# Kernel optimization log

Hardware: AMD Instinct MI355X
Metric: run time of the kernel (lower is better)

The kernel has to match this reference:

```python
"""Hybrid diffusion / flow-matching backbone: 2 interleaved layers over latent tokens with a context prefix.

Layer i uses token mixer (i mod 2): 0 = differential attention (Diff-Transformer) with 2-D axial rotary
positions on the latent grid; 1 = FNet-style Fourier mixing over 8 channel groups. Every layer is followed
by a dense SwiGLU FFN. Every sub-layer uses sandwich RMSNorm (pre and post) with adaLN shift/scale/gate from
SiLU(c) (latent tokens) or SiLU(c_ctx) (context tokens) through the layer's linear map.
Context tokens share the trunk weights, read only context tokens, carry no position; latent queries attend
in one softmax to all latent keys plus all context keys.

Inputs:  x (BATCH, SEQ, D_MODEL), c (BATCH, D_MODEL), ctx (BATCH, CTX_LEN, D_MODEL), c_ctx (D_MODEL,), weights.
Output:  latent stream (BATCH, SEQ, D_MODEL).
"""
import math
import jax, jax.numpy as jnp
from jax import lax

D_MODEL = 2048
BATCH = 4
SEQ = 4096
DEPTH = 2

GRID_W = 64
CTX_LEN = 256
N_MIXERS = 2
N_ATTN_LAYERS = (DEPTH + N_MIXERS - 1) // N_MIXERS
N_FOURIER_LAYERS = DEPTH // N_MIXERS
HEAD_DIM = 64
VALUE_DIM = 2 * HEAD_DIM
N_HEADS = D_MODEL // VALUE_DIM
Q_WIDTH = N_HEADS * 2 * HEAD_DIM
ATTN_WIDTH = N_HEADS * VALUE_DIM
ATTN_SCALE = HEAD_DIM ** -0.5
Q_BLOCK = 128
ROPE_THETA = 10000.0
ROPE_FREQS = HEAD_DIM // 4
FOURIER_GROUPS = 8
FOURIER_WIDTH = D_MODEL
FOURIER_GROUP_DIM = FOURIER_WIDTH // FOURIER_GROUPS
FFN_HIDDEN = ((8 * D_MODEL // 3 + 255) // 256) * 256
RMS_EPS = 1e-6


def rms_norm(x, g):
    xf = x.astype(jnp.float32)
    y = xf * lax.rsqrt(jnp.mean(xf * xf, axis=-1, keepdims=True) + RMS_EPS)
    return (y * g.astype(jnp.float32)).astype(x.dtype)


def ada_params(cond, w_mod, b_mod):
    m = jax.nn.silu(cond) @ w_mod + b_mod
    return jnp.split(m[..., None, :], 6, axis=-1)


def modulate(h, shift, scale):
    return h * (1.0 + scale) + shift


def axial_rope_tables(n_tokens):
    rows_count = n_tokens // GRID_W
    row = jnp.repeat(jnp.arange(rows_count), GRID_W)
    col = jnp.tile(jnp.arange(GRID_W), rows_count)
    inv_freq = ROPE_THETA ** (-jnp.arange(ROPE_FREQS, dtype=jnp.float32) / ROPE_FREQS)
    ang = jnp.stack([row[:, None] * inv_freq, col[:, None] * inv_freq], axis=1)
    return jnp.cos(ang), jnp.sin(ang)


def apply_axial_rope(x, cos, sin):
    xs = x.reshape(x.shape[:-1] + (2, 2, ROPE_FREQS))
    xa, xb = xs[..., 0, :], xs[..., 1, :]
    c = cos[None, :, None, None].astype(x.dtype)
    s = sin[None, :, None, None].astype(x.dtype)
    out = jnp.stack([xa * c - xb * s, xb * c + xa * s], axis=-2)
    return out.reshape(x.shape)


def diff_attention(h_lat, h_ctx, w_qkv, w_o, lam, subln_g, lambda_init, cos, sin, with_ctx_queries):
    B, N, _ = h_lat.shape
    Lc = h_ctx.shape[1]
    lf = lam.astype(jnp.float32)
    lam_full = jnp.exp(jnp.sum(lf[0] * lf[1])) - jnp.exp(jnp.sum(lf[2] * lf[3])) + lambda_init

    q_l, k_l, v_l = jnp.split(h_lat @ w_qkv, [Q_WIDTH, 2 * Q_WIDTH], axis=-1)
    q_l = apply_axial_rope(q_l.reshape(B, N, N_HEADS, 2, HEAD_DIM), cos, sin)
    k_l = apply_axial_rope(k_l.reshape(B, N, N_HEADS, 2, HEAD_DIM), cos, sin)
    v_l = v_l.reshape(B, N, N_HEADS, VALUE_DIM)
    k_c, v_c = jnp.split(h_ctx @ w_qkv[:, Q_WIDTH:], 2, axis=-1)
    k_c = k_c.reshape(B, Lc, N_HEADS, 2, HEAD_DIM)
    v_c = v_c.reshape(B, Lc, N_HEADS, VALUE_DIM)
    k_all = jnp.concatenate([k_l, k_c], axis=1)
    v_all = jnp.concatenate([v_l, v_c], axis=1)

    def attend(q, k, v):
        s = jnp.einsum('bqhcd,bkhcd->bhcqk', q, k).astype(jnp.float32) * ATTN_SCALE
        p = jax.nn.softmax(s, axis=-1)
        a = (p[:, :, 0] - lam_full * p[:, :, 1]).astype(v.dtype)
        o = jnp.einsum('bhqk,bkhe->bqhe', a, v)
        o = rms_norm(o, subln_g) * (1.0 - lambda_init)
        return o.reshape(o.shape[0], o.shape[1], ATTN_WIDTH)

    n_blocks = N // Q_BLOCK
    q_blocks = q_l.reshape(B, n_blocks, Q_BLOCK, N_HEADS, 2, HEAD_DIM).swapaxes(0, 1)
    o_l = lax.map(lambda qb: attend(qb, k_all, v_all), q_blocks)
    y_l = o_l.swapaxes(0, 1).reshape(B, N, ATTN_WIDTH) @ w_o
    y_c = None
    if with_ctx_queries:
        q_c = (h_ctx @ w_qkv[:, :Q_WIDTH]).reshape(B, Lc, N_HEADS, 2, HEAD_DIM)
        y_c = attend(q_c, k_c, v_c) @ w_o
    return y_l, y_c


def fourier_mix(h, w_in, w_out):
    B, N, _ = h.shape
    u = (h @ w_in).reshape(B, N, FOURIER_GROUPS, FOURIER_GROUP_DIM).astype(jnp.float32)
    f = jnp.fft.fft2(u, axes=(1, 3), norm='ortho').real
    return f.astype(h.dtype).reshape(B, N, FOURIER_WIDTH) @ w_out


def swiglu(h, w_gu, w_down):
    g, u = jnp.split(h @ w_gu, 2, axis=-1)
    return (jax.nn.silu(g) * u) @ w_down


def setup_inputs(seed: int = 0) -> dict:
    key = jax.random.key(seed)
    ks = jax.random.split(key, 16)
    nrm = jax.random.normal
    D = D_MODEL
    return {
        'x': nrm(ks[0], (BATCH, SEQ, D), jnp.float32),
        'c': nrm(ks[1], (BATCH, D), jnp.float32),
        'ctx': nrm(ks[2], (BATCH, CTX_LEN, D), jnp.float32),
        'c_ctx': nrm(ks[3], (D,), jnp.float32),
        'mod_w': nrm(ks[4], (DEPTH, D, 6 * D), jnp.float32) * (0.5 * D ** -0.5),
        'mod_b': 0.01 * nrm(ks[5], (DEPTH, 6 * D), jnp.float32),
        'norm_g': 1.0 + 0.05 * nrm(ks[6], (DEPTH, 4, D), jnp.float32),
        'ffn_w_gu': nrm(ks[7], (DEPTH, D, 2 * FFN_HIDDEN), jnp.float32) * D ** -0.5,
        'ffn_w_down': nrm(ks[8], (DEPTH, FFN_HIDDEN, D), jnp.float32) * FFN_HIDDEN ** -0.5,
        'attn_w_qkv': nrm(ks[9], (N_ATTN_LAYERS, D, 2 * Q_WIDTH + ATTN_WIDTH), jnp.float32) * D ** -0.5,
        'attn_w_o': nrm(ks[10], (N_ATTN_LAYERS, ATTN_WIDTH, D), jnp.float32) * ATTN_WIDTH ** -0.5,
        'attn_lambda': 0.1 * nrm(ks[11], (N_ATTN_LAYERS, 4, HEAD_DIM), jnp.float32),
        'attn_subln_g': 1.0 + 0.05 * nrm(ks[12], (N_ATTN_LAYERS, VALUE_DIM), jnp.float32),
        'four_w_in': nrm(ks[13], (N_FOURIER_LAYERS, D, FOURIER_WIDTH), jnp.float32) * D ** -0.5,
        'four_w_out': nrm(ks[14], (N_FOURIER_LAYERS, FOURIER_WIDTH, D), jnp.float32) * FOURIER_WIDTH ** -0.5,
    }


def reference(x, c, ctx, c_ctx, mod_w, mod_b, norm_g, ffn_w_gu, ffn_w_down, attn_w_qkv, attn_w_o,
              attn_lambda, attn_subln_g, four_w_in, four_w_out):
    n_tokens = x.shape[1]
    cos, sin = axial_rope_tables(n_tokens)
    x_c = ctx
    last_ctx_reader = max(i for i in range(DEPTH) if i % N_MIXERS == 0)
    for i in range(DEPTH):
        j = i // N_MIXERS
        is_attn = (i % N_MIXERS) == 0
        ctx_update = i < last_ctx_reader
        need_h_c = ctx_update or (is_attn and i <= last_ctx_reader)
        g = norm_g[i]
        sh1, sc1, gt1, sh2, sc2, gt2 = ada_params(c, mod_w[i], mod_b[i])
        h_l = modulate(rms_norm(x, g[0]), sh1, sc1)
        if need_h_c:
            csh1, csc1, cgt1, csh2, csc2, cgt2 = ada_params(c_ctx, mod_w[i], mod_b[i])
            h_c = modulate(rms_norm(x_c, g[0]), csh1, csc1)
        if is_attn:
            lambda_init = 0.8 - 0.6 * math.exp(-0.3 * i)
            y_l, y_c = diff_attention(h_l, h_c, attn_w_qkv[j], attn_w_o[j], attn_lambda[j], attn_subln_g[j],
                                      lambda_init, cos, sin, ctx_update)
        else:
            y_l = fourier_mix(h_l, four_w_in[j], four_w_out[j])
            y_c = fourier_mix(h_c, four_w_in[j], four_w_out[j]) if ctx_update else None
        x = x + gt1 * rms_norm(y_l, g[1])
        x = x + gt2 * rms_norm(swiglu(modulate(rms_norm(x, g[2]), sh2, sc2), ffn_w_gu[i], ffn_w_down[i]), g[3])
        if ctx_update:
            x_c = x_c + cgt1 * rms_norm(y_c, g[1])
            x_c = x_c + cgt2 * rms_norm(swiglu(modulate(rms_norm(x_c, g[2]), csh2, csc2), ffn_w_gu[i], ffn_w_down[i]), g[3])
    return x
```

## Files before the change

### kernel.hip

```cpp
#include <hip/hip_runtime.h>
#include <hip/hip_cooperative_groups.h>
#include <cstdio>
#include <cstdint>
namespace cg = cooperative_groups;

#define LAS __attribute__((address_space(3)))
typedef unsigned short bf16_t;
typedef short bf16x8 __attribute__((ext_vector_type(8)));
typedef short s16x4 __attribute__((ext_vector_type(4)));
typedef float f32x4 __attribute__((ext_vector_type(4)));
typedef float f32x2 __attribute__((ext_vector_type(2)));
typedef float f32x16 __attribute__((ext_vector_type(16)));
typedef unsigned u32x4 __attribute__((ext_vector_type(4)));
typedef unsigned u32x2 __attribute__((ext_vector_type(2)));

constexpr int D = 2048, NB = 4, SEQ = 4096, M = NB * SEQ, LC = 256, MC = NB * LC, MT = M + MC;
constexpr int NH = 16, HD = 64, VD = 128, NQKV = 6144, FF = 5632, NGU = 2 * FF, SK = SEQ + LC;
constexpr float RMS_EPS = 1e-6f;
constexpr float QSCALE = 0.125f * 1.4426950408889634f;

constexpr size_t MiB = 1u << 20;
constexpr size_t WS_ADA = 1 * MiB;
constexpr size_t WS_ROPE = 1 * MiB + 768 * 1024;
constexpr size_t WS_D1 = 2 * MiB;
// ... 276 lines not shown
                    } else dst = V + ((size_t)((b * NH + h) * SK + tok)) * VD + wc * 32 + 8 * fq;
                    u32x4 w; w.x = cvt_pk_bf16(v0[0], v0[1]); w.y = cvt_pk_bf16(v0[2], v0[3]); w.z = cvt_pk_bf16(v1[0], v1[1]); w.w = cvt_pk_bf16(v1[2], v1[3]);
                    *(u32x4*)dst = w;
                }
            }
    }
};
}

namespace att {
constexpr int NT = SK / 64;
constexpr int PD = 3, NS = PD + 1;
constexpr int KSL = 16384, VSL = 16384;
constexpr int KR = 0, VR = NS * KSL;
constexpr int XCH = 0, OST = 65536, SUBG = 132 * 1024, LAMO = SUBG + 512;
static_assert(VR + NS * VSL <= SUBG, "attention rings overlap the constants");
constexpr float THR = 8.f;
__device__ __forceinline__ float xmax(float v) { auto rr = __builtin_amdgcn_permlane32_swap(__float_as_uint(v), __float_as_uint(v), false, false); return fmaxf(__uint_as_float(rr[0]), __uint_as_float(rr[1])); }
__device__ __forceinline__ float xsum(float v) { auto rr = __builtin_amdgcn_permlane32_swap(__float_as_uint(v), __float_as_uint(v), false, false); return __uint_as_float(rr[0]) + __uint_as_float(rr[1]); }
#define MX3(a, b, c) __builtin_fmaxf(__builtin_fmaxf((a), (b)), (c))

__device__ __forceinline__ void attn_unit(int b, int h, int qb, const bf16_t* Q, const bf16_t* K, const bf16_t* V, bf16_t* O, LAS unsigned char* lds) {
    int tid = threadIdx.x; asm volatile("" : "+v"(tid));
    const int lane = tid & 63, r32 = lane & 31, hi = lane >> 5; const int wid = __builtin_amdgcn_readfirstlane(tid >> 6);
    const int cm = wid >> 2, wq = wid & 3;
    const bf16_t* Qp = Q + ((size_t)(((b * NH + h) * 2 + cm) * SEQ + qb * 128 + wq * 32 + r32)) * HD + hi * 8;
    const int kkey = tid >> 3;
    const bf16_t* K0g = K + ((size_t)((b * NH + h) * 2) * SK) * HD + (size_t)kkey * HD + (((tid & 7) ^ ((kkey >> 1) & 7)) * 8);
    const bf16_t* K1g = K0g + (size_t)SK * HD;
    const bf16_t* Vg0 = V + (size_t)((b * NH + h) * SK) * VD + (size_t)((((tid >> 6) & 3) * 16) + ((tid >> 2) & 15)) * VD + (tid >> 8) * 32 + (tid & 3) * 8;
    const bf16_t* Vg1 = Vg0 + 64;
    const unsigned wbase = (unsigned)wid * 1024u;
    const unsigned lds_base = (unsigned)(size_t)lds;
#define GLDS16(gsrc, ldsoff) do { unsigned keep_; const unsigned dst_ = (unsigned)__builtin_amdgcn_readfirstlane((int)(lds_base + (ldsoff))); \
        asm volatile("s_mov_b32 %0, m0\n\ts_mov_b32 m0, %2\n\ts_nop 0\n\tglobal_load_lds_dwordx4 %1, off\n\ts_mov_b32 m0, %0" : "=&s"(keep_) : "v"(gsrc), "s"(dst_) : "memory"); } while (0)
#define ATT_DMAK(t, sl) do { const size_t ko_ = (size_t)(t) * 64 * HD; \
        GLDS16(K0g + ko_, KR + (sl) * KSL + wbase); GLDS16(K1g + ko_, KR + (sl) * KSL + 8192 + wbase); } while (0)
#define ATT_DMAV(t, sl) do { const size_t vo_ = (size_t)(t) * 64 * VD; \
        GLDS16(Vg0 + vo_, VR + (sl) * VSL + wbase); GLDS16(Vg1 + vo_, VR + (sl) * VSL + 8192 + wbase); } while (0)
#define ATT_WAITBAR(N) do { asm volatile("s_waitcnt vmcnt(%0)" :: "n"(N) : "memory"); __builtin_amdgcn_s_barrier(); } while (0)
    ATT_DMAK(0, 0);
#pragma unroll
    for (int j = 0; j < PD; ++j) { ATT_DMAV(j, j); ATT_DMAK(j + 1, j + 1); }
    bf16x8 qr[4];
#pragma unroll
    for (int d0 = 0; d0 < 4; ++d0) qr[d0] = *(const bf16x8*)(Qp + d0 * 16);
    f32x16 o[4];
#pragma unroll
    for (int e = 0; e < 4; ++e) o[e] = (f32x16){};
    float mrun = -1e30f, lsum = 0.f;
    int kro4[4];
#pragma unroll
    for (int d0 = 0; d0 < 4; ++d0) kro4[d0] = cm * 8192 + r32 * 128 + (((2 * d0 + hi) ^ ((r32 >> 1) & 7)) * 16);
    const int vro = VR + ((lane >> 4) & 1) * 32 + (lane & 3) * 8 + (4 * hi + ((lane & 15) >> 2)) * 64;
#define ATT_QK(P0, P1, so) do { P0 = (f32x16){}; P1 = (f32x16){}; _Pragma("unroll") for (int d0 = 0; d0 < 4; ++d0) { \
        const bf16x8 k0_ = *(const LAS bf16x8*)(lds + (so) + kro4[d0]); const bf16x8 k1_ = *(const LAS bf16x8*)(lds + (so) + kro4[d0] + 4096); \
        P0 = __builtin_amdgcn_mfma_f32_32x32x16_bf16(k0_, qr[d0], P0, 0, 0, 0); P1 = __builtin_amdgcn_mfma_f32_32x32x16_bf16(k1_, qr[d0], P1, 0, 0, 0); } } while (0)
    f32x16 pA0, pA1, pB0, pB1;
    ATT_WAITBAR(4 * PD);
    ATT_QK(pA0, pA1, KR);
    float mxc;
    { float a_ = -1e30f;
#pragma unroll
      for (int j = 0; j < 16; ++j) a_ = MX3(a_, pA0[j], pA1[j]);
      mxc = xmax(a_); }
    ATT_WAITBAR(4 * (PD - 1));
    int sl0 = 0, sl1 = 1;
#define SBAR() __builtin_amdgcn_sched_barrier(0)
#define VTR(ks, eb, half) __builtin_bit_cast(s16x4, __builtin_amdgcn_ds_read_tr16_b64_v4i16((LAS s16x4*)(lds + sl0 * VSL + vro + (eb) * 4096 + (ks) * 1024 + (half) * 512)))
#define ATT_STEP(P0, P1, N0, N1, t) do { \
        if (__any(mxc > mrun + THR)) { const float mn_ = fmaxf(mrun, mxc), al_ = __builtin_amdgcn_exp2f(mrun - mn_); mrun = mn_; lsum *= al_; \
            _Pragma("unroll") for (int e = 0; e < 4; ++e) _Pragma("unroll") for (int i = 0; i < 16; ++i) o[e][i] *= al_; } \
        SBAR(); \
        ATT_DMAK((t) + 1 + PD, sl0); ATT_DMAV((t) + PD, (sl0 == 0 ? NS - 1 : sl0 - 1)); \
        bf16x8 kf_[8]; \
        _Pragma("unroll") for (int d0 = 0; d0 < 4; ++d0) { kf_[2 * d0] = *(const LAS bf16x8*)(lds + KR + sl1 * KSL + kro4[d0]); kf_[2 * d0 + 1] = *(const LAS bf16x8*)(lds + KR + sl1 * KSL + kro4[d0] + 4096); } \
        s16x4 vl_[4][4], vh_[4][4]; \
        _Pragma("unroll") for (int eb = 0; eb < 4; ++eb) { vl_[0][eb] = VTR(0, eb, 0); vh_[0][eb] = VTR(0, eb, 1); } \
        SBAR(); \
        N0 = (f32x16){}; N1 = (f32x16){}; \
        float ls_ = 0.f; unsigned w0_[8], w1_[8]; \
        _Pragma("unroll") for (int i = 0; i < 8; ++i) { \
            if ((i & 1) == 0) N0 = __builtin_amdgcn_mfma_f32_32x32x16_bf16(kf_[i], qr[i >> 1], N0, 0, 0, 0); \
            else              N1 = __builtin_amdgcn_mfma_f32_32x32x16_bf16(kf_[i], qr[i >> 1], N1, 0, 0, 0); \
            P0[2 * i] = __builtin_amdgcn_exp2f(P0[2 * i] - mrun); P0[2 * i + 1] = __builtin_amdgcn_exp2f(P0[2 * i + 1] - mrun); \
            P1[2 * i] = __builtin_amdgcn_exp2f(P1[2 * i] - mrun); P1[2 * i + 1] = __builtin_amdgcn_exp2f(P1[2 * i + 1] - mrun); \
            ls_ += (P0[2 * i] + P0[2 * i + 1]) + (P1[2 * i] + P1[2 * i + 1]); \
            w0_[i] = cvt_pk_bf16(P0[2 * i], P0[2 * i + 1]); w1_[i] = cvt_pk_bf16(P1[2 * i], P1[2 * i + 1]); \
            SBAR(); } \
        lsum += ls_; \
        bf16x8 pa_[4]; \
        pa_[0] = __builtin_bit_cast(bf16x8, (u32x4){w0_[0], w0_[1], w0_[2], w0_[3]}); pa_[1] = __builtin_bit_cast(bf16x8, (u32x4){w0_[4], w0_[5], w0_[6], w0_[7]}); \
        pa_[2] = __builtin_bit_cast(bf16x8, (u32x4){w1_[0], w1_[1], w1_[2], w1_[3]}); pa_[3] = __builtin_bit_cast(bf16x8, (u32x4){w1_[4], w1_[5], w1_[6], w1_[7]}); \
        float mxn_ = -1e30f; \
        _Pragma("unroll") for (int ks = 0; ks < 4; ++ks) { \
            _Pragma("unroll") for (int eb = 0; eb < 4; ++eb) { \
                const bf16x8 vf_ = (bf16x8){vl_[ks][eb][0], vl_[ks][eb][1], vl_[ks][eb][2], vl_[ks][eb][3], vh_[ks][eb][0], vh_[ks][eb][1], vh_[ks][eb][2], vh_[ks][eb][3]}; \
                o[eb] = __builtin_amdgcn_mfma_f32_32x32x16_bf16(vf_, pa_[ks], o[eb], 0, 0, 0); \
                if (ks < 3) { vl_[ks + 1][eb] = VTR(ks + 1, eb, 0); vh_[ks + 1][eb] = VTR(ks + 1, eb, 1); } \
                mxn_ = MX3(mxn_, N0[ks * 4 + eb], N1[ks * 4 + eb]); \
                SBAR(); } } \
        mxc = xmax(mxn_); \
        SBAR(); \
        asm volatile("s_waitcnt vmcnt(%0) lgkmcnt(0)" :: "n"(4 * (PD - 1)) : "memory"); __builtin_amdgcn_s_barrier(); \
        SBAR(); \
        sl0 = sl1; sl1 = (sl1 == NS - 1) ? 0 : sl1 + 1; \
    } while (0)
    for (int t = 0; t < NT; t += 2) {
        ATT_STEP(pA0, pA1, pB0, pB1, t);
        ATT_STEP(pB0, pB1, pA0, pA1, t + 1);
    }
    asm volatile("s_waitcnt vmcnt(0)" ::: "memory"); __builtin_amdgcn_s_barrier();
#undef SBAR
#undef VTR
#undef ATT_STEP
#undef ATT_QK
#undef ATT_DMAK
#undef GLDS16
#undef ATT_DMAV
#undef ATT_WAITBAR
    const float linv = 1.f / xsum(lsum);
    LAS float* xch = (LAS float*)(lds + XCH) + wq * 64 * 64 + lane;
    if (cm == 1) {
#pragma unroll
        for (int e = 0; e < 4; ++e)
#pragma unroll
            for (int i = 0; i < 16; ++i) xch[(e * 16 + i) * 64] = o[e][i] * linv;
    }
    __syncthreads();
    if (cm == 0) {
        const float lam = *(const LAS float*)(lds + LAMO);
        float ss = 0.f;
#pragma unroll
        for (int e = 0; e < 4; ++e)
#pragma unroll
            for (int i = 0; i < 16; ++i) { const float v = o[e][i] * linv - lam * xch[(e * 16 + i) * 64]; o[e][i] = v; ss += v * v; }
        ss = xsum(ss);
        const float rn = __builtin_amdgcn_rsqf(ss * (1.f / VD) + RMS_EPS);
        const LAS float* sg = (const LAS float*)(lds + SUBG);
        LAS unsigned char* stg = lds + OST + wq * (32 * 272);
#pragma unroll
        for (int e = 0; e < 4; ++e)
#pragma unroll
            for (int i4 = 0; i4 < 4; ++i4) { const int e0 = 32 * e + 8 * i4 + 4 * hi;
                const f32x4 g4 = *(const LAS f32x4*)(sg + e0);
                u32x2 w; w.x = cvt_pk_bf16(o[e][4 * i4] * rn * g4[0], o[e][4 * i4 + 1] * rn * g4[1]); w.y = cvt_pk_bf16(o[e][4 * i4 + 2] * rn * g4[2], o[e][4 * i4 + 3] * rn * g4[3]);
                *(LAS u32x2*)(stg + r32 * 272 + e0 * 2) = w; }
        asm volatile("s_waitcnt lgkmcnt(0)" ::: "memory");
        bf16_t* Ow = O + ((size_t)(b * SEQ + qb * 128 + wq * 32)) * D + h * VD;
#pragma unroll
// ... 43 lines not shown
        const unsigned gen = old / nloc;
        if (old + 1u == (gen + 1u) * nloc) {
            __builtin_amdgcn_fence(__ATOMIC_RELEASE, "agent");
            asm volatile("s_waitcnt vmcnt(0)" ::: "memory");
            const unsigned og = xb_add(&bar[XB_TOP], 1u);
            const unsigned tg = og / nx;
            if (og + 1u == (tg + 1u) * nx) xb_add(&bar[XB_TOPGEN], 1u);
            else XB_SPIN(xb_ld(&bar[XB_TOPGEN]) == tg, bar);
            __builtin_amdgcn_fence(__ATOMIC_ACQUIRE, "agent");
            xb_add(&bar[XB_XGEN(x)], 1u);
            asm volatile("s_waitcnt vmcnt(0)" ::: "memory");
        } else {
            XB_SPIN(xb_ld(&bar[XB_XGEN(x)]) == gen, bar);
            __builtin_amdgcn_fence(__ATOMIC_ACQUIRE, "agent");
            asm volatile("s_waitcnt vmcnt(0)" ::: "memory");
        }
    }
    __syncthreads();
}
constexpr int LDS_BARST = 140 * 1024;

#ifndef PH_MASK
#define PH_MASK 0xFFFFFFu
#endif
#ifndef REP_ATT
#define REP_ATT 1
#endif
#ifndef REP_GU
#define REP_GU 1
#endif
#ifndef REP_SYNC
#define REP_SYNC 0
#endif
#ifndef REP_P0
#define REP_P0 1
#endif
#define PH(k) if constexpr ((PH_MASK >> (k)) & 1u)
struct Args {
    const float *x, *c, *ctx, *c_ctx, *mod_w, *mod_b, *norm_g, *w_gu, *w_dn, *w_qkv, *w_o, *lam, *subg, *w_in, *w_out;
    float* out; unsigned char* ws;
};

__device__ __forceinline__ void transpose_item(const float* W, int K, int Nsrc, int Ndst, bf16_t* WT, int mode, LAS float* scr, int item, int lane) {
    const int nblk = Ndst / 32, kb = item / nblk, nb = item % nblk, k0 = 64 * kb, n0 = 32 * nb, i = lane & 31;
    int src;
    if (mode == 1 && n0 < 4096) src = n0 + ((i >> 2) & 1) * 16 + ((i >> 3) & 3) * 4 + (i & 3);
    else if (mode == 2) { const int tile = n0 >> 8, r0 = n0 & 255; src = (r0 < 128 ? tile * 128 + r0 : FF + tile * 128 + r0 - 128) + i; }
    else src = n0 + i;
#pragma unroll 8
    for (int q = 0; q < 32; ++q) { const int kk = 2 * q + (lane >> 5); scr[kk * 33 + i] = W[(size_t)(k0 + kk) * Nsrc + src]; }
    asm volatile("s_waitcnt lgkmcnt(0)" ::: "memory");
    const int c = lane & 7;
#pragma unroll
    for (int j = 0; j < 4; ++j) { const int n = (lane >> 3) + 8 * j; const LAS float* s = scr + (8 * c) * 33 + n;
        u32x4 o; o.x = cvt_pk_bf16(s[0 * 33], s[1 * 33]); o.y = cvt_pk_bf16(s[2 * 33], s[3 * 33]); o.z = cvt_pk_bf16(s[4 * 33], s[5 * 33]); o.w = cvt_pk_bf16(s[6 * 33], s[7 * 33]);
        *(u32x4*)(WT + (size_t)(n0 + n) * K + k0 + 8 * c) = o; }
    asm volatile("s_waitcnt lgkmcnt(0)" ::: "memory");
}

__device__ __forceinline__ void row_op(int lane, const bf16_t* y, const float* xin, const float* gate, const float* gy, float* xout,
                                       const float* gh, const float* sh, const float* sc, bf16_t* hb) {
    asm volatile("" : "+v"(lane));
    f32x4 v[8];
#pragma unroll
    for (int j = 0; j < 8; ++j) v[j] = *(const f32x4*)(xin + j * 256 + lane * 4);
    if (y) {
        u32x2 yw[8]; float ss = 0.f;
#pragma unroll
        for (int j = 0; j < 8; ++j) { yw[j] = *(const u32x2*)(y + j * 256 + lane * 4);
            const float a = bflo(yw[j].x), b = bfhi(yw[j].x), c = bflo(yw[j].y), d = bfhi(yw[j].y); ss += (a * a + b * b) + (c * c + d * d); }
        const float ry = __builtin_amdgcn_rsqf(wave_sum(ss) * (1.f / D) + RMS_EPS);
#pragma unroll
        for (int j = 0; j < 8; ++j) { const f32x4 g4 = *(const f32x4*)(gate + j * 256 + lane * 4), w4 = *(const f32x4*)(gy + j * 256 + lane * 4);
            const f32x4 yv = {bflo(yw[j].x), bfhi(yw[j].x), bflo(yw[j].y), bfhi(yw[j].y)};
            v[j] = v[j] + g4 * (yv * ry * w4); }
#pragma unroll
        for (int j = 0; j < 8; ++j) *(f32x4*)(xout + j * 256 + lane * 4) = v[j];
    }
    if (hb) {
        float ss = 0.f;
#pragma unroll
        for (int j = 0; j < 8; ++j) ss += (v[j].x * v[j].x + v[j].y * v[j].y) + (v[j].z * v[j].z + v[j].w * v[j].w);
        const float r = __builtin_amdgcn_rsqf(wave_sum(ss) * (1.f / D) + RMS_EPS);
#pragma unroll
        for (int j = 0; j < 8; ++j) { const f32x4 g4 = *(const f32x4*)(gh + j * 256 + lane * 4), s4 = *(const f32x4*)(sh + j * 256 + lane * 4), c4 = *(const f32x4*)(sc + j * 256 + lane * 4);
            const f32x4 hv = v[j] * r * g4 * (c4 + 1.f) + s4;
            u32x2 w; w.x = cvt_pk_bf16(hv.x, hv.y); w.y = cvt_pk_bf16(hv.z, hv.w);
            *(u32x2*)(hb + j * 256 + lane * 4) = w; }
    }
}

__global__ void __launch_bounds__(512, 2) fwd_megakernel(Args a) {
    extern __shared__ __attribute__((aligned(16))) unsigned char lds_raw[];
    LAS unsigned char* lds = (LAS unsigned char*)lds_raw;
    cg::grid_group grid = cg::this_grid();
    const int tid = threadIdx.x, lane = tid & 63, wave = __builtin_amdgcn_readfirstlane(tid >> 6);
    const int G = gridDim.x, bx = blockIdx.x;
    const int gw = bx * 8 + wave, NGW = G * 8;
    if (tid < 2) ((LAS unsigned*)(lds + LDS_BARST))[tid] = 0u;
    if (tid == 0) (void)xb_add(&((unsigned*)a.ws)[XB_XCNT(xb_xcc_id())], 1u);
    __syncthreads();
#define GRID_BAR() xcd_barrier((unsigned*)WSB, (volatile LAS unsigned*)(lds + LDS_BARST))
#define WSB ({ unsigned char* _w = a.ws; asm volatile("" : "+s"(_w)); _w; })
#define ADA ((float*)(WSB + WS_ADA))
#define ROPE ((float*)(WSB + WS_ROPE))
#define D1T ((bf16_t*)(WSB + WS_D1))
#define D2T ((bf16_t*)(WSB + WS_D2))
#define CS2 ((bf16_t*)(WSB + WS_CS2))
#define TWT ((f32x2*)(WSB + WS_TW))
#define Wqkv ((bf16_t*)(WSB + WS_WQKV))
#define Wo ((bf16_t*)(WSB + WS_WO))
#define Win ((bf16_t*)(WSB + WS_WIN))
#define Wout ((bf16_t*)(WSB + WS_WOUT))
#define Wgu ((bf16_t*)(WSB + WS_WGU))
#define Wdn ((bf16_t*)(WSB + WS_WDN))
#define HB ((bf16_t*)(WSB + WS_HB))
#define YB ((bf16_t*)(WSB + WS_YB))
#define Qb ((bf16_t*)(WSB + WS_Q))
#define Kb ((bf16_t*)(WSB + WS_K))
#define Vb ((bf16_t*)(WSB + WS_V))
#define Ob ((bf16_t*)(WSB + WS_O))
// ... 30 lines not shown
            }
        }
        __syncthreads();
        LAS float* scr = (LAS float*)(lds + wave * 8704);
        constexpr int I_QKV = 32 * 192, I_SQ = 32 * 64, I_GU = 32 * 352, I_DN = 88 * 64;
        constexpr int NITEMS = I_QKV + 3 * I_SQ + 2 * I_GU + 2 * I_DN;
        for (int it = gw; it < NITEMS; it += NGW) {
            int r = it;
            if (r < I_QKV) { transpose_item(a.w_qkv, D, NQKV, NQKV, Wqkv, 1, scr, r, lane); continue; } r -= I_QKV;
            if (r < I_SQ) { transpose_item(a.w_o, D, D, D, Wo, 0, scr, r, lane); continue; } r -= I_SQ;
            if (r < I_SQ) { transpose_item(a.w_in, D, D, D, Win, 0, scr, r, lane); continue; } r -= I_SQ;
            if (r < I_SQ) { transpose_item(a.w_out, D, D, D, Wout, 0, scr, r, lane); continue; } r -= I_SQ;
            if (r < 2 * I_GU) { const int l = r / I_GU; transpose_item(a.w_gu + (size_t)l * D * NGU, D, NGU, NGU, Wgu + (size_t)l * NGU * D, 2, scr, r % I_GU, lane); continue; } r -= 2 * I_GU;
            { const int l = r / I_DN; transpose_item(a.w_dn + (size_t)l * FF * D, FF, D, D, Wdn + (size_t)l * D * FF, 0, scr, r % I_DN, lane); }
        }
        const int gt = bx * 512 + tid, NGT = G * 512;
        if (gt < 1024) { const int pos = gt >> 4, f = gt & 15; const float inv = powf(10000.f, -(float)f / 16.f); const float ang = (float)pos * inv;
            ROPE[gt] = cosf(ang); ROPE[1024 + gt] = sinf(ang); }
        for (int i = gt; i < 256 * 128; i += NGT) { const int m = i >> 7, k = i & 127, part = m >> 7, rp = (m >> 6) & 1, k1 = m & 63, rp2 = k >> 6, aa = k & 63;
            float sv, cv; sincospif((float)((k1 * aa) & 63) * (1.f / 32.f), &sv, &cv); const float v = (rp == rp2) ? (part ? -sv : cv) * 0.125f : 0.f;
            D1T[i] = (bf16_t)(cvt_pk_bf16(v, v) & 0xffffu); }
        for (int i = gt; i < 256 * 256; i += NGT) { const int m = i >> 8, k = i & 255, kp = m >> 7, po = (m >> 6) & 1, k2 = m & 63, kp2 = k >> 7, part = (k >> 6) & 1, rp = (k >> 5) & 1, r = 2 * (k & 31) + rp;
            float sv, cv; sincospif((float)((k2 * r) & 63) * (1.f / 32.f), &sv, &cv);
            const float v = (kp == kp2) ? (po == 0 ? (part == 0 ? cv : sv) : (part == 0 ? -sv : cv)) * 0.125f : 0.f;
            D2T[i] = (bf16_t)(cvt_pk_bf16(v, v) & 0xffffu); }
        for (int i = gt; i < 256 * 512; i += NGT) { const int kc = i >> 9, k = i & 511, part = k >> 8, cc = k & 255;
            float sv, cv; sincospif((float)((kc * cc) & 255) * (1.f / 128.f), &sv, &cv); const float v = (part ? sv : cv) * (1.f / 16.f);
            CS2[i] = (bf16_t)(cvt_pk_bf16(v, v) & 0xffffu); }
        for (int i = gt; i < 4096; i += NGT) { float sv, cv; sincospif((float)i * (1.f / 2048.f), &sv, &cv); TWT[i] = (f32x2){cv, sv}; }
    }
    grid.sync();

    for (int rs = 0; rs < REP_SYNC; ++rs) GRID_BAR();
    for (int row = gw; row < MT; row += NGW) {
        const bool lat = row < M; const int r = lat ? (row >> 12) : 4;
        const float* xin = lat ? a.x + (size_t)row * D : a.ctx + (size_t)(row - M) * D;
        const float* ad = ADA + (size_t)r * 6 * D;
        row_op(lane, nullptr, xin, nullptr, nullptr, nullptr, a.norm_g, ad, ad + D, HB + (size_t)row * D);
    }
    GRID_BAR();

    PH(0) { pg8::Gemm g{HB, Wqkv, D, D, D}; pg8::SchedQKV S{G, bx}; pg8::EpiQKV E{Qb, Kb, Vb, ROPE};
      pg8::gemm_phase(lds, g, S, E); }
    GRID_BAR();

    {
        if (tid < 128) ((LAS float*)(lds + att::SUBG))[tid] = a.subg[tid] * 0.8f;
        if (wave == 0) { const float p01 = wave_sum(a.lam[lane] * a.lam[64 + lane]), p23 = wave_sum(a.lam[128 + lane] * a.lam[192 + lane]);
            if (lane == 0) *(LAS float*)(lds + att::LAMO) = expf(p01) - expf(p23) + 0.2f; }
        __syncthreads();
        for (int rep = 0; rep < REP_ATT; ++rep)
        if (G == 256) { for (int i = 0; i < 8; ++i) { const int bh = (bx & 7) * 8 + i, qb = bx >> 3; att::attn_unit(bh >> 4, bh & 15, qb, Qb, Kb, Vb, Ob, lds); } }
        else { for (int u = bx; u < 2048; u += G) { const int bh = u >> 5, qb = u & 31; att::attn_unit(bh >> 4, bh & 15, qb, Qb, Kb, Vb, Ob, lds); } }
    }
    GRID_BAR();

    PH(1) { pg8::Gemm g{Ob, Wo, D, D, D}; pg8::SchedStd S{64, 8, G, bx, D, D, D}; pg8::EpiPlain E{YB, D}; pg8::gemm_phase(lds, g, S, E); }
    GRID_BAR();

    for (int row = gw; row < M; row += NGW) { const float* ad = ADA + (size_t)(row >> 12) * 6 * D;
        row_op(lane, YB + (size_t)row * D, a.x + (size_t)row * D, ad + 2 * D, a.norm_g + D, a.out + (size_t)row * D, a.norm_g + 2 * D, ad + 3 * D, ad + 4 * D, HB + (size_t)row * D); }
    GRID_BAR();

    for (int repg = 0; repg < REP_GU; ++repg)
    PH(2) { pg8::Gemm g{HB, Wgu, D, D, D}; pg8::SchedStd S{64, 44, G, bx, D, D, 0}; pg8::EpiSwiGLU E{HID}; pg8::gemm_phase(lds, g, S, E); }
    GRID_BAR();
    PH(3) { pg8::Gemm g{HID, Wdn, FF, FF, FF}; pg8::SchedStd S{64, 8, G, bx, FF, FF, D}; pg8::EpiPlain E{YB, D}; pg8::gemm_phase(lds, g, S, E); }
    GRID_BAR();

    for (int row = gw; row < M; row += NGW) { const float* ad = ADA + (size_t)(row >> 12) * 6 * D; const float* ad1 = ADA + (size_t)(5 + (row >> 12)) * 6 * D;
        row_op(lane, YB + (size_t)row * D, a.out + (size_t)row * D, ad + 5 * D, a.norm_g + 3 * D, a.out + (size_t)row * D, a.norm_g + 4 * D, ad1, ad1 + D, HB + (size_t)((row & ~4095) + (row & 63) * 64 + ((row & 4095) >> 6)) * D); }
    GRID_BAR();

    PH(4) { pg8::Gemm g{Win, HB, D, D, D}; pg8::SchedInT S{G, bx}; pg8::EpiPlain E{Ub, SEQ}; pg8::gemm_phase(lds, g, S, E); }
    GRID_BAR();
    PH(5) { pg8::Gemm g{D1T, Ub, 128, 128, 128}; pg8::SchedCols S{G, bx, 1024, 128}; pg8::EpiFft1 E{A2b, TWT}; pg8::gemm_phase(lds, g, S, E); }
    GRID_BAR();
    PH(6) { pg8::Gemm g{D2T, A2b, 256, 256, 256}; pg8::SchedCols S{G, bx, 1024, 256}; pg8::EpiFft2 E{Xb}; pg8::gemm_phase(lds, g, S, E); }
    GRID_BAR();
    PH(10) { pg8::Gemm g{Xb, CS2, 4096, 512, 512}; pg8::SchedChan S{G, bx}; pg8::EpiPlain E{Fb, D}; pg8::gemm_phase(lds, g, S, E); }
    GRID_BAR();
    PH(7) { pg8::Gemm g{Fb, Wout, D, D, D}; pg8::SchedStd S{64, 8, G, bx, D, D, D}; pg8::EpiPlain E{YB, D}; pg8::gemm_phase(lds, g, S, E); }
    GRID_BAR();

    for (int row = gw; row < M; row += NGW) { const float* ad = ADA + (size_t)(5 + (row >> 12)) * 6 * D; const float* ng = a.norm_g + 4 * D;
        row_op(lane, YB + (size_t)row * D, a.out + (size_t)row * D, ad + 2 * D, ng + D, a.out + (size_t)row * D, ng + 2 * D, ad + 3 * D, ad + 4 * D, HB + (size_t)row * D); }
    GRID_BAR();

    PH(8) { pg8::Gemm g{HB, Wgu + (size_t)NGU * D, D, D, D}; pg8::SchedStd S{64, 44, G, bx, D, D, 0}; pg8::EpiSwiGLU E{HID}; pg8::gemm_phase(lds, g, S, E); }
    GRID_BAR();
    PH(9) { pg8::Gemm g{HID, Wdn + (size_t)D * FF, FF, FF, FF}; pg8::SchedStd S{64, 8, G, bx, FF, FF, D}; pg8::EpiPlain E{YB, D}; pg8::gemm_phase(lds, g, S, E); }
    GRID_BAR();

    for (int row = gw; row < M; row += NGW) { const float* ad = ADA + (size_t)(5 + (row >> 12)) * 6 * D; const float* ng = a.norm_g + 4 * D;
        row_op(lane, YB + (size_t)row * D, a.out + (size_t)row * D, ad + 5 * D, ng + 3 * D, a.out + (size_t)row * D, nullptr, nullptr, nullptr, nullptr); }
}

extern "C" void kernel_launch(void* const* d_in, const int* in_sizes, int n_in, void* d_out, int out_size, void* d_ws, size_t ws_size, hipStream_t stream) {
    static int grid = 0;
    if (grid == 0) {
        if (n_in != 15 || in_sizes[0] != M * D || out_size != M * D || ws_size < WS_END) {
            fprintf(stderr, "kernel_launch: unexpected shapes / workspace (n_in %d, in0 %d, out %d, ws %zu, need %zu)\n", n_in, n_in > 0 ? in_sizes[0] : -1, out_size, ws_size, (size_t)WS_END);
            grid = -1; return; }
        int dev = 0, cus = 0, per_cu = 0;
        hipGetDevice(&dev);
        hipDeviceGetAttribute(&cus, hipDeviceAttributeMultiprocessorCount, dev);
        if (hipFuncSetAttribute((const void*)fwd_megakernel, hipFuncAttributeMaxDynamicSharedMemorySize, LDS_BYTES) != hipSuccess) { fprintf(stderr, "kernel_launch: hipFuncSetAttribute failed\n"); grid = -1; return; }
        hipOccupancyMaxActiveBlocksPerMultiprocessor(&per_cu, (const void*)fwd_megakernel, 512, LDS_BYTES);
        if (per_cu < 1) { fprintf(stderr, "kernel_launch: occupancy query says %d blocks per CU\n", per_cu); per_cu = 1; }
        (void)hipGetLastError();
        grid = cus * 1;
    }
    if (grid < 0) return;
    if (hipMemsetAsync(d_ws, 0, 16384, stream) != hipSuccess) { fprintf(stderr, "kernel_launch: hipMemsetAsync of the barrier words failed\n"); return; }
    Args a{};
    a.x = (const float*)d_in[0]; a.c = (const float*)d_in[1]; a.ctx = (const float*)d_in[2]; a.c_ctx = (const float*)d_in[3];
    a.mod_w = (const float*)d_in[4]; a.mod_b = (const float*)d_in[5]; a.norm_g = (const float*)d_in[6]; a.w_gu = (const float*)d_in[7]; a.w_dn = (const float*)d_in[8];
    a.w_qkv = (const float*)d_in[9]; a.w_o = (const float*)d_in[10]; a.lam = (const float*)d_in[11]; a.subg = (const float*)d_in[12]; a.w_in = (const float*)d_in[13]; a.w_out = (const float*)d_in[14];
    a.out = (float*)d_out; a.ws = (unsigned char*)d_ws;
    void* args[] = {&a};
    hipError_t e = hipLaunchCooperativeKernel((const void*)fwd_megakernel, dim3(grid), dim3(512), args, LDS_BYTES, stream);
    if (e != hipSuccess) fprintf(stderr, "cooperative launch failed: %s (grid %d)\n", hipGetErrorString(e), grid);
}
```

Baseline: 4.391 ms.

## Rotate attention key-tile order, deepen K prefetch, specialize row-norm phases

The attention loop now starts each query block at a rotated key tile, which staggers which KV tiles concurrent blocks read. It also prefetches K one tile further ahead, initializes the running max from the first tile, and interleaves exp2 and the next K loads with the PV MFMAs, deciding the rescale before the PV accumulation. Separately, the row-wise RMSNorm/adaLN phases are replaced by a templated row_phase in which each wave is pinned to one batch and hoists the per-channel modulation vectors into registers, folding gain and scale into one multiply. Changing the key order alters float summation order, and the hand-written DMA schedule assumes PD==3.

```diff
diff --git a/kernel.hip b/kernel.hip
--- a/kernel.hip
+++ b/kernel.hip
@@ -332,23 +332,24 @@
     const bf16_t* Vg1 = Vg0 + 64;
     const unsigned wbase = (unsigned)wid * 1024u;
     const unsigned lds_base = (unsigned)(size_t)lds;
+    const int toff = (qb * 17) % NT;
 #define GLDS16(gsrc, ldsoff) do { unsigned keep_; const unsigned dst_ = (unsigned)__builtin_amdgcn_readfirstlane((int)(lds_base + (ldsoff))); \
         asm volatile("s_mov_b32 %0, m0\n\ts_mov_b32 m0, %2\n\ts_nop 0\n\tglobal_load_lds_dwordx4 %1, off\n\ts_mov_b32 m0, %0" : "=&s"(keep_) : "v"(gsrc), "s"(dst_) : "memory"); } while (0)
-#define ATT_DMAK(t, sl) do { const size_t ko_ = (size_t)(t) * 64 * HD; \
+#define ATT_TILE(t) ({ int tt_ = (t) + toff; if (tt_ >= NT) tt_ -= NT; if (tt_ >= NT) tt_ -= NT; tt_; })
+#define ATT_DMAK(t, sl) do { const size_t ko_ = (size_t)ATT_TILE(t) * 64 * HD; \
         GLDS16(K0g + ko_, KR + (sl) * KSL + wbase); GLDS16(K1g + ko_, KR + (sl) * KSL + 8192 + wbase); } while (0)
-#define ATT_DMAV(t, sl) do { const size_t vo_ = (size_t)(t) * 64 * VD; \
+#define ATT_DMAV(t, sl) do { const size_t vo_ = (size_t)ATT_TILE(t) * 64 * VD; \
         GLDS16(Vg0 + vo_, VR + (sl) * VSL + wbase); GLDS16(Vg1 + vo_, VR + (sl) * VSL + 8192 + wbase); } while (0)
 #define ATT_WAITBAR(N) do { asm volatile("s_waitcnt vmcnt(%0)" :: "n"(N) : "memory"); __builtin_amdgcn_s_barrier(); } while (0)
-    ATT_DMAK(0, 0);
-#pragma unroll
-    for (int j = 0; j < PD; ++j) { ATT_DMAV(j, j); ATT_DMAK(j + 1, j + 1); }
+    static_assert(PD == 3, "the DMA schedule below is written for PD = 3 (4-slot rings)");
+    ATT_DMAK(0, 0); ATT_DMAK(1, 1); ATT_DMAV(0, 0); ATT_DMAK(2, 2); ATT_DMAV(1, 1); ATT_DMAK(3, 3); ATT_DMAV(2, 2);
     bf16x8 qr[4];
 #pragma unroll
     for (int d0 = 0; d0 < 4; ++d0) qr[d0] = *(const bf16x8*)(Qp + d0 * 16);
     f32x16 o[4];
 #pragma unroll
     for (int e = 0; e < 4; ++e) o[e] = (f32x16){};
-    float mrun = -1e30f, lsum = 0.f;
+    float mrun, lsum = 0.f;
     int kro4[4];
 #pragma unroll
     for (int d0 = 0; d0 < 4; ++d0) kro4[d0] = cm * 8192 + r32 * 128 + (((2 * d0 + hi) ^ ((r32 >> 1) & 7)) * 16);
@@ -357,34 +358,35 @@
         const bf16x8 k0_ = *(const LAS bf16x8*)(lds + (so) + kro4[d0]); const bf16x8 k1_ = *(const LAS bf16x8*)(lds + (so) + kro4[d0] + 4096); \
         P0 = __builtin_amdgcn_mfma_f32_32x32x16_bf16(k0_, qr[d0], P0, 0, 0, 0); P1 = __builtin_amdgcn_mfma_f32_32x32x16_bf16(k1_, qr[d0], P1, 0, 0, 0); } } while (0)
     f32x16 pA0, pA1, pB0, pB1;
-    ATT_WAITBAR(4 * PD);
+    ATT_WAITBAR(12);
     ATT_QK(pA0, pA1, KR);
-    float mxc;
     { float a_ = -1e30f;
 #pragma unroll
       for (int j = 0; j < 16; ++j) a_ = MX3(a_, pA0[j], pA1[j]);
-      mxc = xmax(a_); }
-    ATT_WAITBAR(4 * (PD - 1));
+      mrun = xmax(a_);
+#pragma unroll
+      for (int j = 0; j < 16; ++j) { pA0[j] = __builtin_amdgcn_exp2f(pA0[j] - mrun); pA1[j] = __builtin_amdgcn_exp2f(pA1[j] - mrun); } }
+    asm volatile("s_waitcnt lgkmcnt(0)" ::: "memory"); __builtin_amdgcn_s_barrier();
+    ATT_DMAK(4, 0);
+    ATT_WAITBAR(8);
+    bf16x8 kf[8];
+#pragma unroll
+    for (int d0 = 0; d0 < 4; ++d0) { kf[2 * d0] = *(const LAS bf16x8*)(lds + KR + 1 * KSL + kro4[d0]); kf[2 * d0 + 1] = *(const LAS bf16x8*)(lds + KR + 1 * KSL + kro4[d0] + 4096); }
+    asm volatile("s_waitcnt lgkmcnt(0)" ::: "memory"); __builtin_amdgcn_s_barrier();
     int sl0 = 0, sl1 = 1;
 #define SBAR() __builtin_amdgcn_sched_barrier(0)
 #define VTR(ks, eb, half) __builtin_bit_cast(s16x4, __builtin_amdgcn_ds_read_tr16_b64_v4i16((LAS s16x4*)(lds + sl0 * VSL + vro + (eb) * 4096 + (ks) * 1024 + (half) * 512)))
 #define ATT_STEP(P0, P1, N0, N1, t) do { \
-        if (__any(mxc > mrun + THR)) { const float mn_ = fmaxf(mrun, mxc), al_ = __builtin_amdgcn_exp2f(mrun - mn_); mrun = mn_; lsum *= al_; \
-            _Pragma("unroll") for (int e = 0; e < 4; ++e) _Pragma("unroll") for (int i = 0; i < 16; ++i) o[e][i] *= al_; } \
-        SBAR(); \
-        ATT_DMAK((t) + 1 + PD, sl0); ATT_DMAV((t) + PD, (sl0 == 0 ? NS - 1 : sl0 - 1)); \
-        bf16x8 kf_[8]; \
-        _Pragma("unroll") for (int d0 = 0; d0 < 4; ++d0) { kf_[2 * d0] = *(const LAS bf16x8*)(lds + KR + sl1 * KSL + kro4[d0]); kf_[2 * d0 + 1] = *(const LAS bf16x8*)(lds + KR + sl1 * KSL + kro4[d0] + 4096); } \
+        ATT_DMAK((t) + 5, sl1); ATT_DMAV((t) + 3, (sl0 == 0 ? NS - 1 : sl0 - 1)); \
+        const int sl2_ = (sl1 == NS - 1) ? 0 : sl1 + 1; \
         s16x4 vl_[4][4], vh_[4][4]; \
         _Pragma("unroll") for (int eb = 0; eb < 4; ++eb) { vl_[0][eb] = VTR(0, eb, 0); vh_[0][eb] = VTR(0, eb, 1); } \
         SBAR(); \
         N0 = (f32x16){}; N1 = (f32x16){}; \
         float ls_ = 0.f; unsigned w0_[8], w1_[8]; \
         _Pragma("unroll") for (int i = 0; i < 8; ++i) { \
-            if ((i & 1) == 0) N0 = __builtin_amdgcn_mfma_f32_32x32x16_bf16(kf_[i], qr[i >> 1], N0, 0, 0, 0); \
-            else              N1 = __builtin_amdgcn_mfma_f32_32x32x16_bf16(kf_[i], qr[i >> 1], N1, 0, 0, 0); \
-            P0[2 * i] = __builtin_amdgcn_exp2f(P0[2 * i] - mrun); P0[2 * i + 1] = __builtin_amdgcn_exp2f(P0[2 * i + 1] - mrun); \
-            P1[2 * i] = __builtin_amdgcn_exp2f(P1[2 * i] - mrun); P1[2 * i + 1] = __builtin_amdgcn_exp2f(P1[2 * i + 1] - mrun); \
+            if ((i & 1) == 0) N0 = __builtin_amdgcn_mfma_f32_32x32x16_bf16(kf[i], qr[i >> 1], N0, 0, 0, 0); \
+            else              N1 = __builtin_amdgcn_mfma_f32_32x32x16_bf16(kf[i], qr[i >> 1], N1, 0, 0, 0); \
             ls_ += (P0[2 * i] + P0[2 * i + 1]) + (P1[2 * i] + P1[2 * i + 1]); \
             w0_[i] = cvt_pk_bf16(P0[2 * i], P0[2 * i + 1]); w1_[i] = cvt_pk_bf16(P1[2 * i], P1[2 * i + 1]); \
             SBAR(); } \
@@ -392,19 +394,26 @@
         bf16x8 pa_[4]; \
         pa_[0] = __builtin_bit_cast(bf16x8, (u32x4){w0_[0], w0_[1], w0_[2], w0_[3]}); pa_[1] = __builtin_bit_cast(bf16x8, (u32x4){w0_[4], w0_[5], w0_[6], w0_[7]}); \
         pa_[2] = __builtin_bit_cast(bf16x8, (u32x4){w1_[0], w1_[1], w1_[2], w1_[3]}); pa_[3] = __builtin_bit_cast(bf16x8, (u32x4){w1_[4], w1_[5], w1_[6], w1_[7]}); \
-        float mxn_ = -1e30f; \
+        float al_ = 1.f; bool resc_ = false; float mxn_ = -1e30f; \
         _Pragma("unroll") for (int ks = 0; ks < 4; ++ks) { \
             _Pragma("unroll") for (int eb = 0; eb < 4; ++eb) { \
                 const bf16x8 vf_ = (bf16x8){vl_[ks][eb][0], vl_[ks][eb][1], vl_[ks][eb][2], vl_[ks][eb][3], vh_[ks][eb][0], vh_[ks][eb][1], vh_[ks][eb][2], vh_[ks][eb][3]}; \
                 o[eb] = __builtin_amdgcn_mfma_f32_32x32x16_bf16(vf_, pa_[ks], o[eb], 0, 0, 0); \
                 if (ks < 3) { vl_[ks + 1][eb] = VTR(ks + 1, eb, 0); vh_[ks + 1][eb] = VTR(ks + 1, eb, 1); } \
-                mxn_ = MX3(mxn_, N0[ks * 4 + eb], N1[ks * 4 + eb]); \
+                if (ks == 0) { _Pragma("unroll") for (int j = 0; j < 4; ++j) mxn_ = MX3(mxn_, N0[eb * 4 + j], N1[eb * 4 + j]); } \
+                if (ks == 1 || ks == 3) { const int i_ = (ks >> 1) * 4 + eb; \
+                    N0[2 * i_] = __builtin_amdgcn_exp2f(N0[2 * i_] - mrun); N0[2 * i_ + 1] = __builtin_amdgcn_exp2f(N0[2 * i_ + 1] - mrun); \
+                    N1[2 * i_] = __builtin_amdgcn_exp2f(N1[2 * i_] - mrun); N1[2 * i_ + 1] = __builtin_amdgcn_exp2f(N1[2 * i_ + 1] - mrun); } \
+                if (ks == 2) { kf[2 * eb] = *(const LAS bf16x8*)(lds + KR + sl2_ * KSL + kro4[eb]); kf[2 * eb + 1] = *(const LAS bf16x8*)(lds + KR + sl2_ * KSL + kro4[eb] + 4096); } \
+                SBAR(); } \
+            if (ks == 0) { mxn_ = xmax(mxn_); \
+                if ((t) + 1 < NT && __any(mxn_ > mrun + THR)) { const float mn_ = fmaxf(mrun, mxn_); al_ = __builtin_amdgcn_exp2f(mrun - mn_); mrun = mn_; lsum *= al_; resc_ = true; } \
                 SBAR(); } } \
-        mxc = xmax(mxn_); \
+        if (resc_) { _Pragma("unroll") for (int e = 0; e < 4; ++e) _Pragma("unroll") for (int i = 0; i < 16; ++i) o[e][i] *= al_; } \
         SBAR(); \
-        asm volatile("s_waitcnt vmcnt(%0) lgkmcnt(0)" :: "n"(4 * (PD - 1)) : "memory"); __builtin_amdgcn_s_barrier(); \
+        asm volatile("s_waitcnt vmcnt(8) lgkmcnt(0)" ::: "memory"); __builtin_amdgcn_s_barrier(); \
         SBAR(); \
-        sl0 = sl1; sl1 = (sl1 == NS - 1) ? 0 : sl1 + 1; \
+        sl0 = sl1; sl1 = sl2_; \
     } while (0)
     for (int t = 0; t < NT; t += 2) {
         ATT_STEP(pA0, pA1, pB0, pB1, t);
@@ -416,6 +425,7 @@
 #undef ATT_STEP
 #undef ATT_QK
 #undef ATT_DMAK
+#undef ATT_TILE
 #undef GLDS16
 #undef ATT_DMAV
 #undef ATT_WAITBAR
@@ -525,6 +535,9 @@
 #ifndef REP_SYNC
 #define REP_SYNC 0
 #endif
+#ifndef REP_ROW
+#define REP_ROW 1
+#endif
 #ifndef REP_P0
 #define REP_P0 1
 #endif
@@ -580,6 +593,47 @@
             const f32x4 hv = v[j] * r * g4 * (c4 + 1.f) + s4;
             u32x2 w; w.x = cvt_pk_bf16(hv.x, hv.y); w.y = cvt_pk_bf16(hv.z, hv.w);
             *(u32x2*)(hb + j * 256 + lane * 4) = w; }
+    }
+}
+
+template <bool HAS_Y, bool HAS_H>
+__device__ __forceinline__ void row_phase(int lane, int gw, int NGW, const bf16_t* Y, const float* Xin, float* Xout, const float* ada_layer, int cg, const float* gy,
+                                          const float* gh, int csh, int csc, bf16_t* Hout, bool perm) {
+    asm volatile("" : "+v"(lane));
+    const int b = gw & 3;
+    const float* ad = ada_layer + (size_t)b * 6 * D;
+    f32x4 pa[8], pb[8], pc[8];
+#pragma unroll
+    for (int j = 0; j < 8; ++j) { const int c = j * 256 + lane * 4;
+        if (HAS_Y) pa[j] = *(const f32x4*)(ad + cg * D + c) * *(const f32x4*)(gy + c);
+        if (HAS_H) { pb[j] = *(const f32x4*)(gh + c) * (*(const f32x4*)(ad + csc * D + c) + 1.f); pc[j] = *(const f32x4*)(ad + csh * D + c); } }
+    for (int idx = gw; idx < M; idx += NGW) {
+        const int t = idx >> 2; const size_t row = (size_t)b * SEQ + t;
+        f32x4 v[8];
+#pragma unroll
+        for (int j = 0; j < 8; ++j) v[j] = *(const f32x4*)(Xin + row * D + j * 256 + lane * 4);
+        if (HAS_Y) {
+            u32x2 yw[8]; float ss = 0.f;
+#pragma unroll
+            for (int j = 0; j < 8; ++j) { yw[j] = *(const u32x2*)(Y + row * D + j * 256 + lane * 4);
+                const float a0 = bflo(yw[j].x), a1 = bfhi(yw[j].x), a2 = bflo(yw[j].y), a3 = bfhi(yw[j].y); ss += (a0 * a0 + a1 * a1) + (a2 * a2 + a3 * a3); }
+            const float ry = __builtin_amdgcn_rsqf(wave_sum(ss) * (1.f / D) + RMS_EPS);
+#pragma unroll
+            for (int j = 0; j < 8; ++j) { const f32x4 yv = {bflo(yw[j].x), bfhi(yw[j].x), bflo(yw[j].y), bfhi(yw[j].y)};
+                v[j] = v[j] + pa[j] * (yv * ry);
+                *(f32x4*)(Xout + row * D + j * 256 + lane * 4) = v[j]; }
+        }
+        if (HAS_H) {
+            float ss = 0.f;
+#pragma unroll
+            for (int j = 0; j < 8; ++j) ss += (v[j].x * v[j].x + v[j].y * v[j].y) + (v[j].z * v[j].z + v[j].w * v[j].w);
+            const float r = __builtin_amdgcn_rsqf(wave_sum(ss) * (1.f / D) + RMS_EPS);
+            const size_t hrow = perm ? (size_t)b * SEQ + (t & 63) * 64 + (t >> 6) : row;
+#pragma unroll
+            for (int j = 0; j < 8; ++j) { const f32x4 hv = v[j] * r * pb[j] + pc[j];
+                u32x2 w; w.x = cvt_pk_bf16(hv.x, hv.y); w.y = cvt_pk_bf16(hv.z, hv.w);
+                *(u32x2*)(Hout + hrow * D + j * 256 + lane * 4) = w; }
+        }
     }
 }
 
@@ -676,12 +730,9 @@
     grid.sync();
 
     for (int rs = 0; rs < REP_SYNC; ++rs) GRID_BAR();
-    for (int row = gw; row < MT; row += NGW) {
-        const bool lat = row < M; const int r = lat ? (row >> 12) : 4;
-        const float* xin = lat ? a.x + (size_t)row * D : a.ctx + (size_t)(row - M) * D;
-        const float* ad = ADA + (size_t)r * 6 * D;
-        row_op(lane, nullptr, xin, nullptr, nullptr, nullptr, a.norm_g, ad, ad + D, HB + (size_t)row * D);
-    }
+    row_phase<false, true>(lane, gw, NGW, nullptr, a.x, nullptr, ADA, 0, nullptr, a.norm_g, 0, 1, HB, false);
+    for (int row = M + gw; row < MT; row += NGW) { const float* ad = ADA + (size_t)4 * 6 * D;
+        row_op(lane, nullptr, a.ctx + (size_t)(row - M) * D, nullptr, nullptr, nullptr, a.norm_g, ad, ad + D, HB + (size_t)row * D); }
     GRID_BAR();
 
     PH(0) { pg8::Gemm g{HB, Wqkv, D, D, D}; pg8::SchedQKV S{G, bx}; pg8::EpiQKV E{Qb, Kb, Vb, ROPE};
@@ -702,8 +753,7 @@
     PH(1) { pg8::Gemm g{Ob, Wo, D, D, D}; pg8::SchedStd S{64, 8, G, bx, D, D, D}; pg8::EpiPlain E{YB, D}; pg8::gemm_phase(lds, g, S, E); }
     GRID_BAR();
 
-    for (int row = gw; row < M; row += NGW) { const float* ad = ADA + (size_t)(row >> 12) * 6 * D;
-        row_op(lane, YB + (size_t)row * D, a.x + (size_t)row * D, ad + 2 * D, a.norm_g + D, a.out + (size_t)row * D, a.norm_g + 2 * D, ad + 3 * D, ad + 4 * D, HB + (size_t)row * D); }
+    row_phase<true, true>(lane, gw, NGW, YB, a.x, a.out, ADA, 2, a.norm_g + D, a.norm_g + 2 * D, 3, 4, HB, false);
     GRID_BAR();
 
     for (int repg = 0; repg < REP_GU; ++repg)
@@ -712,8 +762,38 @@
     PH(3) { pg8::Gemm g{HID, Wdn, FF, FF, FF}; pg8::SchedStd S{64, 8, G, bx, FF, FF, D}; pg8::EpiPlain E{YB, D}; pg8::gemm_phase(lds, g, S, E); }
     GRID_BAR();
 
-    for (int row = gw; row < M; row += NGW) { const float* ad = ADA + (size_t)(row >> 12) * 6 * D; const float* ad1 = ADA + (size_t)(5 + (row >> 12)) * 6 * D;
-        row_op(lane, YB + (size_t)row * D, a.out + (size_t)row * D, ad + 5 * D, a.norm_g + 3 * D, a.out + (size_t)row * D, a.norm_g + 4 * D, ad1, ad1 + D, HB + (size_t)((row & ~4095) + (row & 63) * 64 + ((row & 4095) >> 6)) * D); }
+    {
+        const int b = gw & 3; int ln = lane; asm volatile("" : "+v"(ln));
+        const float* ad0 = ADA + (size_t)b * 6 * D; const float* ad1 = ADA + (size_t)(5 + b) * 6 * D;
+        f32x4 pa[8], pb[8], pc[8];
+#pragma unroll
+        for (int j = 0; j < 8; ++j) { const int c = j * 256 + ln * 4;
+            pa[j] = *(const f32x4*)(ad0 + 5 * D + c) * *(const f32x4*)(a.norm_g + 3 * D + c);
+            pb[j] = *(const f32x4*)(a.norm_g + 4 * D + c) * (*(const f32x4*)(ad1 + D + c) + 1.f); pc[j] = *(const f32x4*)(ad1 + c); }
+        const bf16_t* Yp = YB; bf16_t* Hp = HB;
+        for (int idx = gw; idx < M; idx += NGW) {
+            const int t = idx >> 2; const size_t row = (size_t)b * SEQ + t;
+            f32x4 v[8]; u32x2 yw[8]; float ss = 0.f;
+#pragma unroll
+            for (int j = 0; j < 8; ++j) v[j] = *(const f32x4*)(a.out + row * D + j * 256 + ln * 4);
+#pragma unroll
+            for (int j = 0; j < 8; ++j) { yw[j] = *(const u32x2*)(Yp + row * D + j * 256 + ln * 4);
+                const float a0 = bflo(yw[j].x), a1 = bfhi(yw[j].x), a2 = bflo(yw[j].y), a3 = bfhi(yw[j].y); ss += (a0 * a0 + a1 * a1) + (a2 * a2 + a3 * a3); }
+            const float ry = __builtin_amdgcn_rsqf(wave_sum(ss) * (1.f / D) + RMS_EPS);
+            float s2 = 0.f;
+#pragma unroll
+            for (int j = 0; j < 8; ++j) { const f32x4 yv = {bflo(yw[j].x), bfhi(yw[j].x), bflo(yw[j].y), bfhi(yw[j].y)};
+                v[j] = v[j] + pa[j] * (yv * ry);
+                *(f32x4*)(a.out + row * D + j * 256 + ln * 4) = v[j];
+                s2 += (v[j].x * v[j].x + v[j].y * v[j].y) + (v[j].z * v[j].z + v[j].w * v[j].w); }
+            const float r = __builtin_amdgcn_rsqf(wave_sum(s2) * (1.f / D) + RMS_EPS);
+            const size_t hrow = (size_t)b * SEQ + (t & 63) * 64 + (t >> 6);
+#pragma unroll
+            for (int j = 0; j < 8; ++j) { const f32x4 hv = v[j] * r * pb[j] + pc[j];
+                u32x2 w; w.x = cvt_pk_bf16(hv.x, hv.y); w.y = cvt_pk_bf16(hv.z, hv.w);
+                *(u32x2*)(Hp + hrow * D + j * 256 + ln * 4) = w; }
+        }
+    }
     GRID_BAR();
 
     PH(4) { pg8::Gemm g{Win, HB, D, D, D}; pg8::SchedInT S{G, bx}; pg8::EpiPlain E{Ub, SEQ}; pg8::gemm_phase(lds, g, S, E); }
@@ -727,8 +807,7 @@
     PH(7) { pg8::Gemm g{Fb, Wout, D, D, D}; pg8::SchedStd S{64, 8, G, bx, D, D, D}; pg8::EpiPlain E{YB, D}; pg8::gemm_phase(lds, g, S, E); }
     GRID_BAR();
 
-    for (int row = gw; row < M; row += NGW) { const float* ad = ADA + (size_t)(5 + (row >> 12)) * 6 * D; const float* ng = a.norm_g + 4 * D;
-        row_op(lane, YB + (size_t)row * D, a.out + (size_t)row * D, ad + 2 * D, ng + D, a.out + (size_t)row * D, ng + 2 * D, ad + 3 * D, ad + 4 * D, HB + (size_t)row * D); }
+    row_phase<true, true>(lane, gw, NGW, YB, a.out, a.out, ADA + (size_t)5 * 6 * D, 2, a.norm_g + 5 * D, a.norm_g + 6 * D, 3, 4, HB, false);
     GRID_BAR();
 
     PH(8) { pg8::Gemm g{HB, Wgu + (size_t)NGU * D, D, D, D}; pg8::SchedStd S{64, 44, G, bx, D, D, 0}; pg8::EpiSwiGLU E{HID}; pg8::gemm_phase(lds, g, S, E); }
@@ -736,8 +815,7 @@
     PH(9) { pg8::Gemm g{HID, Wdn + (size_t)D * FF, FF, FF, FF}; pg8::SchedStd S{64, 8, G, bx, FF, FF, D}; pg8::EpiPlain E{YB, D}; pg8::gemm_phase(lds, g, S, E); }
     GRID_BAR();
 
-    for (int row = gw; row < M; row += NGW) { const float* ad = ADA + (size_t)(5 + (row >> 12)) * 6 * D; const float* ng = a.norm_g + 4 * D;
-        row_op(lane, YB + (size_t)row * D, a.out + (size_t)row * D, ad + 5 * D, ng + 3 * D, a.out + (size_t)row * D, nullptr, nullptr, nullptr, nullptr); }
+    row_phase<true, false>(lane, gw, NGW, YB, a.out, a.out, ADA + (size_t)5 * 6 * D, 5, a.norm_g + 7 * D, nullptr, 0, 0, nullptr, false);
 }
 
 extern "C" void kernel_launch(void* const* d_in, const int* in_sizes, int n_in, void* d_out, int out_size, void* d_ws, size_t ws_size, hipStream_t stream) {
```

Result: no change. 4.339 ms (-1.2%).
